# Kernel optimization log

Measured on AMD Instinct MI355X. Metric: run time of the kernel, lower is better.

Reference implementation:

```python
"""Hybrid chunk-causal streaming-encoder trunk: 4 layers of parallel head groups.

Each layer is one sub-layer with a single mixer:
  x <- x + g(c) * W_out( concat[ FoX(h) * silu(gate_fox), MLA(h) * silu(gate_mla) ] )
  h  = RMSNorm(x) * (1 + scale(c)) + shift(c)
The FoX group holds 8 forgetting-attention heads and the MLA group holds 8
multi-head latent attention heads. One combined input projection feeds both groups
and one output projection merges them. A final RMSNorm closes the trunk.

Inputs:
  x         (BATCH, SEQ, D_MODEL) float32   residual stream
  c         (BATCH, D_MODEL)      float32   per-sequence conditioning vector
  positions (BATCH, SEQ)          int32     absolute frame positions (stream offset + index)
  per-layer parameters stacked on a leading DEPTH axis, plus final_g (D_MODEL,)
Output:
  (BATCH, SEQ, D_MODEL)
"""
import jax, jax.numpy as jnp
from jax import lax
import numpy as np

D_MODEL = 1024
BATCH = 8
SEQ = 4096
DEPTH = 4

CHUNK = 64
Q_BLOCK = 128

D_MIX = D_MODEL
FOX_HEADS = 8
FOX_HEAD_DIM = 64
FOX_W = FOX_HEADS * FOX_HEAD_DIM
MLA_HEADS = 8
MLA_NOPE = 64
MLA_ROPE = 32
MLA_V = 64
MLA_W = MLA_HEADS * MLA_V
Q_LORA = 256
KV_LORA = 128
ROPE_THETA = 10000.0
EPS = 1e-6

IN_SIZES = (FOX_W, FOX_W, FOX_W, FOX_HEADS, FOX_W,
            Q_LORA, KV_LORA, MLA_ROPE, MLA_W)
N_IN = FOX_W * 4 + FOX_HEADS + Q_LORA + KV_LORA + MLA_ROPE + MLA_W


def rms_norm(x, g):
    xf = x.astype(jnp.float32)
    y = xf * lax.rsqrt(jnp.mean(xf * xf, axis=-1, keepdims=True) + EPS) * g.astype(jnp.float32)
    return y.astype(x.dtype)


def to_blocks(a):
    b, s = a.shape[0], a.shape[1]
    return a.reshape((b, s // Q_BLOCK, Q_BLOCK) + a.shape[2:]).swapaxes(0, 1)


def from_blocks(a):
    nb, b, qb = a.shape[0], a.shape[1], a.shape[2]
    return a.swapaxes(0, 1).reshape((b, nb * qb) + a.shape[3:])


def apply_rope(t, cos, sin):
    tf = t.astype(jnp.float32)
    t1, t2 = jnp.split(tf, 2, axis=-1)
    out = jnp.concatenate([t1 * cos - t2 * sin, t2 * cos + t1 * sin], axis=-1)
    return out.astype(t.dtype)


def fox_attention(q, k, v, log_f):
    """Forgetting attention. q,k,v (B,S,H,Dh); log_f (B,S,H) float32.
    logit[t,s] = q_t.k_s / sqrt(Dh) + sum_{s<j<=t} log f_j, for s <= t (per-frame causal)."""
    s_len = q.shape[1]
    cum = jnp.cumsum(log_f, axis=1)
    cum_k = cum.transpose(0, 2, 1)
    key_idx = jnp.arange(s_len)
    scale = FOX_HEAD_DIM ** -0.5

    def block(args):
        qb, cum_qb, start = args
        s = jnp.einsum('bqhd,bkhd->bhqk', qb, k, preferred_element_type=jnp.float32) * scale
        s = s + cum_qb.transpose(0, 2, 1)[..., None] - cum_k[:, :, None, :]
        q_idx = start + jnp.arange(Q_BLOCK)
        mask = key_idx[None, :] <= q_idx[:, None]
        p = jax.nn.softmax(jnp.where(mask, s, -jnp.inf), axis=-1)
        return jnp.einsum('bhqk,bkhd->bqhd', p.astype(v.dtype), v)

    starts = jnp.arange(s_len // Q_BLOCK, dtype=jnp.int32) * Q_BLOCK
    out = lax.map(block, (to_blocks(q), to_blocks(cum), starts))
    return from_blocks(out)


def mla_attention(q_nope, q_rope, k_nope, k_rope, v):
    """Latent attention with decoupled rotary key, block-causal over CHUNK-sized chunks.
    q_nope/k_nope (B,S,H,NOPE); q_rope (B,S,H,ROPE); k_rope (B,S,ROPE) shared; v (B,S,H,V)."""
    s_len = q_nope.shape[1]
    key_chunk = jnp.arange(s_len) // CHUNK
    scale = (MLA_NOPE + MLA_ROPE) ** -0.5

    def block(args):
        qn, qr, start = args
        s = jnp.einsum('bqhd,bkhd->bhqk', qn, k_nope, preferred_element_type=jnp.float32)
        s = s + jnp.einsum('bqhr,bkr->bhqk', qr, k_rope, preferred_element_type=jnp.float32)
        q_chunk = (start + jnp.arange(Q_BLOCK)) // CHUNK
        mask = key_chunk[None, :] <= q_chunk[:, None]
        p = jax.nn.softmax(jnp.where(mask, s * scale, -jnp.inf), axis=-1)
        return jnp.einsum('bhqk,bkhd->bqhd', p.astype(v.dtype), v)

    starts = jnp.arange(s_len // Q_BLOCK, dtype=jnp.int32) * Q_BLOCK
    out = lax.map(block, (to_blocks(q_nope), to_blocks(q_rope), starts))
    return from_blocks(out)


def setup_inputs(seed: int = 0) -> dict:
    key = jax.random.key(seed)
    ks = jax.random.split(key, 16)
    f32 = jnp.float32
    x = jax.random.normal(ks[0], (BATCH, SEQ, D_MODEL), f32)
    c = jax.random.normal(ks[1], (BATCH, D_MODEL), f32)
    offset = jax.random.randint(ks[2], (BATCH,), 0, 16, dtype=jnp.int32) * CHUNK
    positions = (offset[:, None] + jnp.arange(SEQ, dtype=jnp.int32)[None, :]).astype(jnp.int32)
    norm_g = 1.0 + 0.02 * jax.random.normal(ks[3], (DEPTH, D_MODEL), f32)
    w_ada = 0.5 * jax.random.normal(ks[4], (DEPTH, D_MODEL, 3 * D_MODEL), f32) * D_MODEL ** -0.5
    b_ada = 0.02 * jax.random.normal(ks[5], (DEPTH, 3 * D_MODEL), f32)
    w_in = jax.random.normal(ks[6], (DEPTH, D_MODEL, N_IN), f32) * D_MODEL ** -0.5
    b_f = jax.random.uniform(ks[7], (DEPTH, FOX_HEADS), f32, 1.0, 4.0)
    q_norm_g = 1.0 + 0.02 * jax.random.normal(ks[8], (DEPTH, Q_LORA), f32)
    w_uq = jax.random.normal(ks[9], (DEPTH, Q_LORA, MLA_HEADS * (MLA_NOPE + MLA_ROPE)), f32) * Q_LORA ** -0.5
    kv_norm_g = 1.0 + 0.02 * jax.random.normal(ks[10], (DEPTH, KV_LORA), f32)
    w_ukv = jax.random.normal(ks[11], (DEPTH, KV_LORA, MLA_HEADS * (MLA_NOPE + MLA_V)), f32) * KV_LORA ** -0.5
    w_out = jax.random.normal(ks[12], (DEPTH, D_MIX, D_MODEL), f32) * D_MIX ** -0.5
    final_g = 1.0 + 0.02 * jax.random.normal(ks[13], (D_MODEL,), f32)
    return {"x": x, "c": c, "positions": positions, "norm_g": norm_g, "w_ada": w_ada,
            "b_ada": b_ada, "w_in": w_in, "b_f": b_f, "q_norm_g": q_norm_g, "w_uq": w_uq,
            "kv_norm_g": kv_norm_g, "w_ukv": w_ukv, "w_out": w_out, "final_g": final_g}


def reference(x, c, positions, norm_g, w_ada, b_ada, w_in, b_f, q_norm_g, w_uq,
              kv_norm_g, w_ukv, w_out, final_g):
    b, s_len, _ = x.shape
    splits = [int(i) for i in np.cumsum(IN_SIZES)[:-1]]

    inv_freq = 1.0 / (ROPE_THETA ** (jnp.arange(0, MLA_ROPE, 2, dtype=jnp.float32) / MLA_ROPE))
    ang = positions.astype(jnp.float32)[..., None] * inv_freq
    cos, sin = jnp.cos(ang), jnp.sin(ang)

    c_act = jax.nn.silu(c)
    for l in range(DEPTH):
        mod = c_act @ w_ada[l] + b_ada[l]
        shift, scale, gate = jnp.split(mod, 3, axis=-1)
        h = rms_norm(x, norm_g[l]) * (1.0 + scale[:, None, :]) + shift[:, None, :]

        z = h @ w_in[l]
        fq, fk, fv, ff, fg, q_lat, kv_lat, k_r, mg = jnp.split(z, splits, axis=-1)

        log_f = jax.nn.log_sigmoid(ff.astype(jnp.float32) + b_f[l].astype(jnp.float32))
        y_fox = fox_attention(fq.reshape(b, s_len, FOX_HEADS, FOX_HEAD_DIM),
                              fk.reshape(b, s_len, FOX_HEADS, FOX_HEAD_DIM),
                              fv.reshape(b, s_len, FOX_HEADS, FOX_HEAD_DIM), log_f)
        y_fox = y_fox.reshape(b, s_len, FOX_W) * jax.nn.silu(fg)

        q = (rms_norm(q_lat, q_norm_g[l]) @ w_uq[l]).reshape(b, s_len, MLA_HEADS, MLA_NOPE + MLA_ROPE)
        q_nope, q_rope = q[..., :MLA_NOPE], q[..., MLA_NOPE:]
        q_rope = apply_rope(q_rope, cos[:, :, None, :], sin[:, :, None, :])
        kv = (rms_norm(kv_lat, kv_norm_g[l]) @ w_ukv[l]).reshape(b, s_len, MLA_HEADS, MLA_NOPE + MLA_V)
        k_nope, v = kv[..., :MLA_NOPE], kv[..., MLA_NOPE:]
        k_rope = apply_rope(k_r, cos, sin)
        y_mla = mla_attention(q_nope, q_rope, k_nope, k_rope, v)
        y_mla = y_mla.reshape(b, s_len, MLA_W) * jax.nn.silu(mg)

        y = jnp.concatenate([y_fox, y_mla], axis=-1) @ w_out[l]
        x = x + gate[:, None, :] * y

    return rms_norm(x, final_g)
```

## Files before the change

### kernel.hip

```cpp
#include <hip/hip_runtime.h>
#include <hip/hip_cooperative_groups.h>
#include <cstdio>
#include <cstdint>
#include <cmath>
namespace cg = cooperative_groups;
__device__ __forceinline__ int otid(int wave_s) { int l; asm volatile("v_mbcnt_lo_u32_b32 %0, -1, 0\n\tv_mbcnt_hi_u32_b32 %0, -1, %0" : "=v"(l)); int w = wave_s; asm volatile("" : "+s"(w)); return (w << 6) | l; }
namespace pg8 {
#define PG8_LAS __attribute__((address_space(3)))
typedef unsigned short bf16_t;
typedef short bf16x8 __attribute__((ext_vector_type(8)));
typedef float f32x4 __attribute__((ext_vector_type(4)));
typedef unsigned u32x4 __attribute__((ext_vector_type(4)));
constexpr int BM = 256, BK = 64, HALF = 128, HTB = HALF * BK * 2  , STAGE_BYTES = 8 * HTB, NXCD = 8, WGM = 8;

__host__ __device__ __forceinline__ int lds_byte(int r, int c) { const int st = (r >> 4) * 2 + (c >> 5), rr = r & 15, cc = c & 31, ob = rr * 64 + cc * 2; return st * 1024 + (ob ^ (((ob >> 9) & 1) << 5)); }
__host__ __device__ __forceinline__ void stage_rc(int b, int& R, int& C) { const int st = b / 1024, sb = b % 1024, swz = sb ^ (((sb >> 9) & 1) << 5); R = (st >> 1) * 16 + swz / 64; C = (st & 1) * 32 + (swz % 64) / 2; }
__host__ __device__ __forceinline__ int perm32(int rho) { const int n = rho >> 4, i = rho & 15; return 8 * (i >> 2) + 4 * n + (i & 3); }

struct Unit { int pm, pn; };
struct Gemm { const bf16_t* A; const bf16_t* Bt; int M, N, K; };

struct StaticOrder {
    int nM, nN, nwg, G, c;
    __host__ __device__ void init(int M, int N, int G_, int c_) { nM = M / BM; nN = N / BM; nwg = nM * nN; G = G_; c = c_; }
// ... 189 lines not shown
    for (;;) {
        sum = 0u; cnt = 0u; mine = 0u;
#pragma unroll
        for (unsigned j = 0; j < 16; ++j) { const unsigned c = xb_ld(&bar[XB_XCNT(j)]); sum += c; cnt += (c > 0u) ? 1u : 0u; mine = (j == x) ? c : mine; }
        if (sum == G) break;
        __builtin_amdgcn_s_sleep(1);
        if ((++sp & 255u) == 0u) { if (xb_ld(&bar[XB_TMO])) break; if (sp > XB_SPIN_CAP) { atomicAdd(&bar[XB_TMO], 1u); break; } }
    }
    nloc = mine > 0u ? mine : 1u; nx = cnt > 0u ? cnt : 1u;
}
__device__ __forceinline__ void xcd_barrier(unsigned* bar, volatile LAS unsigned* st, int tid) {
    asm volatile("s_waitcnt vmcnt(0)" ::: "memory");
    __syncthreads();
    if (tid == 0) {
        const unsigned x = xb_xcc_id();
        __builtin_amdgcn_s_waitcnt(0);
        unsigned nloc = st[0], nx = st[1];
        if (nloc == 0u) { xcd_barrier_complete(bar, x, nloc, nx); st[0] = nloc; st[1] = nx; }
        const unsigned old = xb_add(&bar[XB_XSUB(x)], 1u);
        const unsigned gen = old / nloc;
        if (old + 1u == (gen + 1u) * nloc) {
            __builtin_amdgcn_fence(__ATOMIC_RELEASE, "agent");
            asm volatile("s_waitcnt vmcnt(0)" ::: "memory");
            const unsigned og = xb_add(&bar[XB_TOP], 1u);
            const unsigned tg = og / nx;
            if (og + 1u == (tg + 1u) * nx) xb_add(&bar[XB_TOPGEN], 1u);
            else XB_SPIN(xb_ld(&bar[XB_TOPGEN]) == tg, bar);
            __builtin_amdgcn_fence(__ATOMIC_ACQUIRE, "agent");
            xb_add(&bar[XB_XGEN(x)], 1u);
            asm volatile("s_waitcnt vmcnt(0)" ::: "memory");
        } else {
            XB_SPIN(xb_ld(&bar[XB_XGEN(x)]) == gen, bar);
            __builtin_amdgcn_fence(__ATOMIC_ACQUIRE, "agent");
            asm volatile("s_waitcnt vmcnt(0)" ::: "memory");
        }
    }
    __syncthreads();
}

using pg8::Unit;
struct EpiIn {
    static constexpr bool PERM = false, AFTER_DRAIN = false;
    unsigned char* ws; const float* BF;
    __device__ __forceinline__ void operator()(const f32x4 (&acc)[2][2][4][2], const Unit& u, int wr, int wc, int fr, int fq) const {
        const int row0 = u.pm * 256 + wr * 64 + fr;
        bf16_t* QF = (bf16_t*)(ws + WS_QF); bf16_t* GATE = (bf16_t*)(ws + WS_GATE); bf16_t* QLAT = (bf16_t*)(ws + WS_QLAT); bf16_t* KVLAT = (bf16_t*)(ws + WS_KVLAT); bf16_t* KR = (bf16_t*)(ws + WS_KR);
        float* LOGF = (float*)(ws + WS_LOGF); float* SSQQ = (float*)(ws + WS_SSQQ); float* SSQK = (float*)(ws + WS_SSQK); const float* COS = (const float*)(ws + WS_COS); const float* SIN = (const float*)(ws + WS_SIN);
        if (u.pn == 8) {
#pragma unroll
            for (int ai = 0; ai < 2; ++ai)
#pragma unroll
                for (int m = 0; m < 4; ++m) {
                    float s = 0.f;
#pragma unroll
                    for (int bj = 0; bj < 2; ++bj)
#pragma unroll
                        for (int n = 0; n < 2; ++n) { const f32x4 x = acc[ai][bj][m][n]; s += (x[0] * x[0] + x[1] * x[1]) + (x[2] * x[2] + x[3] * x[3]); }
                    s += shx(s, 16, fq * 16 + fr); s += shx(s, 32, fq * 16 + fr);
                    if (fq == 0) SSQQ[(size_t)(row0 + ai * 128 + m * 16) * 4 + wc] = s;
                }
        } else if (u.pn == 9) {
#pragma unroll
            for (int ai = 0; ai < 2; ++ai)
#pragma unroll
                for (int m = 0; m < 4; ++m) {
                    float s = 0.f;
#pragma unroll
                    for (int n = 0; n < 2; ++n) { const f32x4 x = acc[ai][0][m][n]; s += (x[0] * x[0] + x[1] * x[1]) + (x[2] * x[2] + x[3] * x[3]); }
                    s += shx(s, 16, fq * 16 + fr); s += shx(s, 32, fq * 16 + fr);
                    if (fq == 0) SSQK[(size_t)(row0 + ai * 128 + m * 16) * 4 + wc] = s;
                }
        }
#pragma unroll
        for (int bj = 0; bj < 2; ++bj) {
            const int gcol = u.pn * 256 + bj * 128 + wc * 32;
            if (gcol < 1536) {
                const int seg = gcol >> 9; bf16_t* base = QF + (size_t)seg * ((WS_KF - WS_QF) / 2); const float sc = seg == 0 ? C2F : 1.f; const int c0 = (gcol & 511) + 4 * fq;
#pragma unroll
                for (int ai = 0; ai < 2; ++ai)
#pragma unroll
                    for (int m = 0; m < 4; ++m) { bf16_t* rp = base + (size_t)(row0 + ai * 128 + m * 16) * 512 + c0;
#pragma unroll
                        for (int n = 0; n < 2; ++n) *(u32x2*)(rp + 16 * n) = pk4(acc[ai][bj][m][n] * sc); }
            } else if (gcol < 2048 || (gcol >= 2464 && gcol < 2976)) {
                const int c0 = (gcol < 2048 ? gcol - 1536 : gcol - 2464 + 512) + 4 * fq;
#pragma unroll
                for (int ai = 0; ai < 2; ++ai)
#pragma unroll
                    for (int m = 0; m < 4; ++m) { bf16_t* rp = GATE + (size_t)(row0 + ai * 128 + m * 16) * 1024 + c0;
#pragma unroll
                        for (int n = 0; n < 2; ++n) *(u32x2*)(rp + 16 * n) = pk4(silu4(acc[ai][bj][m][n])); }
            } else if (gcol < 2304) {
                const int c0 = gcol - 2048 + 4 * fq;
#pragma unroll
                for (int ai = 0; ai < 2; ++ai)
#pragma unroll
                    for (int m = 0; m < 4; ++m) { bf16_t* rp = QLAT + (size_t)(row0 + ai * 128 + m * 16) * 256 + c0;
#pragma unroll
                        for (int n = 0; n < 2; ++n) *(u32x2*)(rp + 16 * n) = pk4(acc[ai][bj][m][n]); }
            } else if (gcol < 2432) {
                const int c0 = gcol - 2304 + 4 * fq;
#pragma unroll
                for (int ai = 0; ai < 2; ++ai)
#pragma unroll
                    for (int m = 0; m < 4; ++m) { bf16_t* rp = KVLAT + (size_t)(row0 + ai * 128 + m * 16) * 128 + c0;
#pragma unroll
                        for (int n = 0; n < 2; ++n) *(u32x2*)(rp + 16 * n) = pk4(acc[ai][bj][m][n]); }
            } else if (gcol < 2464) {
#pragma unroll
                for (int ai = 0; ai < 2; ++ai)
#pragma unroll
                    for (int m = 0; m < 4; ++m) { const size_t row = (size_t)(row0 + ai * 128 + m * 16);
                        const f32x4 cs = *(const f32x4*)(COS + row * 16 + 4 * fq), sn = *(const f32x4*)(SIN + row * 16 + 4 * fq);
                        const f32x4 t1 = acc[ai][bj][m][0], t2 = acc[ai][bj][m][1];
                        const f32x4 o1 = t1 * cs - t2 * sn, o2 = t2 * cs + t1 * sn;
                        bf16_t* rp = KR + row * 32 + 4 * fq; *(u32x2*)(rp) = pk4(o1); *(u32x2*)(rp + 16) = pk4(o2); if (m & 1) asm volatile("" ::: "memory"); }
            } else if (gcol == 2976) {
                if (fq < 2) {
                    const f32x4 bfv = *(const f32x4*)(BF + 4 * fq);
#pragma unroll
                    for (int ai = 0; ai < 2; ++ai)
#pragma unroll
                        for (int m = 0; m < 4; ++m) { const size_t row = (size_t)(row0 + ai * 128 + m * 16); const f32x4 v = acc[ai][bj][m][0] + bfv;
                            *(f32x4*)(LOGF + row * 8 + 4 * fq) = (f32x4){logsig_f(v[0]), logsig_f(v[1]), logsig_f(v[2]), logsig_f(v[3])}; }
                }
            }
        }
    }
};
struct EpiQ {
    static constexpr bool PERM = false, AFTER_DRAIN = false;
    unsigned char* ws;
    __device__ __forceinline__ void operator()(const f32x4 (&acc)[2][2][4][2], const Unit& u, int wr, int wc, int fr, int fq) const {
        const int row0 = u.pm * 256 + wr * 64 + fr;
        const float* SSQ = (const float*)(ws + WS_SSQQ); const float* COS = (const float*)(ws + WS_COS); const float* SIN = (const float*)(ws + WS_SIN); bf16_t* QM = (bf16_t*)(ws + WS_QM);
        float rs[2][4];
#pragma unroll
        for (int ai = 0; ai < 2; ++ai)
#pragma unroll
            for (int m = 0; m < 4; ++m) { const f32x4 s = *(const f32x4*)(SSQ + (size_t)(row0 + ai * 128 + m * 16) * 4); rs[ai][m] = rsqrtf(((s[0] + s[1]) + (s[2] + s[3])) * (1.f / 256.f) + EPS_) * C2M; }
#pragma unroll
        for (int bj = 0; bj < 2; ++bj) {
            const int gcol = u.pn * 256 + bj * 128 + wc * 32; const bool rope = ((gcol >> 5) % 3) == 2;
#pragma unroll
            for (int ai = 0; ai < 2; ++ai)
#pragma unroll
                for (int m = 0; m < 4; ++m) { const size_t row = (size_t)(row0 + ai * 128 + m * 16);
                    f32x4 v0 = acc[ai][bj][m][0] * rs[ai][m], v1 = acc[ai][bj][m][1] * rs[ai][m];
                    if (rope) { const f32x4 cs = *(const f32x4*)(COS + row * 16 + 4 * fq), sn = *(const f32x4*)(SIN + row * 16 + 4 * fq);
                        const f32x4 o1 = v0 * cs - v1 * sn, o2 = v1 * cs + v0 * sn; v0 = o1; v1 = o2; }
                    bf16_t* rp = QM + row * 768 + gcol + 4 * fq; *(u32x2*)(rp) = pk4(v0); *(u32x2*)(rp + 16) = pk4(v1); if (m & 1) asm volatile("" ::: "memory"); }
        }
    }
};
struct EpiKV {
    static constexpr bool PERM = false, AFTER_DRAIN = false;
    unsigned char* ws;
    __device__ __forceinline__ void operator()(const f32x4 (&acc)[2][2][4][2], const Unit& u, int wr, int wc, int fr, int fq) const {
        const int row0 = u.pm * 256 + wr * 64 + fr;
        const float* SSQ = (const float*)(ws + WS_SSQK); bf16_t* KM = (bf16_t*)(ws + WS_KM);
        float rs[2][4];
#pragma unroll
        for (int ai = 0; ai < 2; ++ai)
#pragma unroll
            for (int m = 0; m < 4; ++m) { const f32x4 s = *(const f32x4*)(SSQ + (size_t)(row0 + ai * 128 + m * 16) * 4); rs[ai][m] = rsqrtf(((s[0] + s[1]) + (s[2] + s[3])) * (1.f / 128.f) + EPS_); }
#pragma unroll
        for (int bj = 0; bj < 2; ++bj) {
            const int gcol = u.pn * 256 + bj * 128 + wc * 32; const int head = gcol >> 7, within = gcol & 127;
            bf16_t* base = KM + (within < 64 ? (size_t)0 : (size_t)((WS_VM - WS_KM) / 2)); const int c0 = head * 64 + (within & 63) + 4 * fq;
#pragma unroll
            for (int ai = 0; ai < 2; ++ai)
#pragma unroll
                for (int m = 0; m < 4; ++m) { bf16_t* rp = base + (size_t)(row0 + ai * 128 + m * 16) * 512 + c0;
#pragma unroll
                    for (int n = 0; n < 2; ++n) *(u32x2*)(rp + 16 * n) = pk4(acc[ai][bj][m][n] * rs[ai][m]); }
        }
    }
};
struct EpiOut {
    static constexpr bool PERM = false, AFTER_DRAIN = false;
    const float* XIN; float* XOUT; const float* MODG;
    __device__ __forceinline__ void operator()(const f32x4 (&acc)[2][2][4][2], const Unit& u, int wr, int wc, int fr, int fq) const {
        const int row0 = u.pm * 256 + wr * 64 + fr; const int b = (u.pm * 256) >> 12;
#pragma unroll
        for (int bj = 0; bj < 2; ++bj) {
            const int col = u.pn * 256 + bj * 128 + wc * 32 + 4 * fq;
            const f32x4 g0 = *(const f32x4*)(MODG + (size_t)b * 3072 + col), g1 = *(const f32x4*)(MODG + (size_t)b * 3072 + col + 16);
            f32x4 xi[2][4][2];
#pragma unroll
            for (int ai = 0; ai < 2; ++ai)
#pragma unroll
                for (int m = 0; m < 4; ++m) { const size_t off = (size_t)(row0 + ai * 128 + m * 16) * 1024 + col; xi[ai][m][0] = *(const f32x4*)(XIN + off); xi[ai][m][1] = *(const f32x4*)(XIN + off + 16); }
#pragma unroll
            for (int ai = 0; ai < 2; ++ai)
#pragma unroll
                for (int m = 0; m < 4; ++m) { const size_t off = (size_t)(row0 + ai * 128 + m * 16) * 1024 + col;
                    *(f32x4*)(XOUT + off) = xi[ai][m][0] + g0 * acc[ai][bj][m][0]; *(f32x4*)(XOUT + off + 16) = xi[ai][m][1] + g1 * acc[ai][bj][m][1]; }
            asm volatile("" ::: "memory");
        }
    }
};

__device__ __forceinline__ int crow(int r, int hi) { return (r & 3) + 8 * (r >> 2) + 4 * hi; }
__device__ __forceinline__ bf16x8 vtr2(const LAS unsigned char* p) {
    const v4i16_t lo = __builtin_amdgcn_ds_read_tr16_b64_v4i16((LAS v4i16_t*)p), hi = __builtin_amdgcn_ds_read_tr16_b64_v4i16((LAS v4i16_t*)(p + 512));
    return (bf16x8){lo[0], lo[1], lo[2], lo[3], hi[0], hi[1], hi[2], hi[3]};
}
constexpr int AT_KBUF = 13312, AT_OFF_V = 2 * AT_KBUF, AT_OFF_CK = AT_OFF_V + 2 * 8192, AT_OFF_WS = AT_OFF_CK + 512;

template <bool MLA>
__device__ __forceinline__ void attn_unit(LAS unsigned char* lds, int b, int h, int qb, unsigned char* ws, int wave_s) {
    constexpr int DQK = MLA ? 96 : 64, NDS = DQK / 16, KROW = MLA ? 208 : 144, QP = MLA ? 768 : 512;
    const bf16_t* Q = (const bf16_t*)(ws + (MLA ? WS_QM : WS_QF)); const bf16_t* K = (const bf16_t*)(ws + (MLA ? WS_KM : WS_KF)); const bf16_t* V = (const bf16_t*)(ws + (MLA ? WS_VM : WS_VF));
    const bf16_t* KRp = (const bf16_t*)(ws + WS_KR); const float* CUM = (const float*)(ws + WS_CUM); const bf16_t* GATE = (const bf16_t*)(ws + WS_GATE); bf16_t* Y = (bf16_t*)(ws + WS_H);
    const int tid = otid(wave_s), lane = tid & 63, r32 = lane & 31, hi = lane >> 5; const int wid = __builtin_amdgcn_readfirstlane(tid >> 6);
    const int par = 0;
    const int q0 = qb * 256, qw0 = q0 + wid * 32; const size_t rowbase = (size_t)b * SEQ;
    const int NT = q0 / 64 + 4;
    int t0 = 0;
    if (!MLA) {
        LAS int* tb = (LAS int*)(lds + AT_OFF_WS);
        if (wid == 0) {
            const unsigned* SB = (const unsigned*)(ws + WS_SB) + (size_t)(b * 8 + h) * 2;
            const float sb = sqrtf(__builtin_bit_cast(float, SB[0])) * sqrtf(__builtin_bit_cast(float, SB[1])) * 1.02f + 1.0f;
            const float* cb_ = CUM + (size_t)(b * 8 + h) * SEQ; const float c0 = cb_[q0];
            float Bd = -1e30f; if (lane < NT) Bd = 2.f * sb + c0 - cb_[64 * lane + 63];
            const unsigned long long mk = __ballot(Bd >= -160.f);
            int tmin = mk ? (int)__builtin_ctzll(mk) : 0;
            tmin &= ~1; if (tmin > NT - 4) tmin = NT - 4;
            if (lane == 0) *tb = tmin;
        }
        __syncthreads();
        t0 = __builtin_amdgcn_readfirstlane(*tb);
    }
    bf16x8 qr[NDS];
    { const bf16_t* qp = Q + (rowbase + qw0 + r32) * QP + h * DQK + hi * 8;
#pragma unroll
      for (int ds = 0; ds < NDS; ++ds) qr[ds] = *(const bf16x8*)(qp + ds * 16); }
    const int krow = tid >> 3, kch = tid & 7;
    const bf16_t* kgu = K + rowbase * 512 + h * 64; const unsigned koff = (unsigned)(krow * 512 + kch * 8); const int kdst = krow * KROW + kch * 16;
    const bf16_t* krgu = KRp + rowbase * 32; const unsigned kroff = (unsigned)((tid >> 2) * 32 + (tid & 3) * 8); const int krdst = (tid >> 2) * KROW + 128 + (tid & 3) * 16;
    const int vdh = tid >> 8, vrow = (tid >> 2) & 63, vc4 = tid & 3;
    const bf16_t* vgu = V + rowbase * 512 + h * 64; const unsigned voff = (unsigned)(vrow * 512 + vdh * 32 + vc4 * 8); const int vdst = AT_OFF_V + vdh * 4096 + vrow * 64 + vc4 * 16;
    const float* ckgu = CUM + (size_t)(b * 8 + h) * SEQ; const unsigned ckoff = (unsigned)(tid & 63);
    u32x4 kreg, krreg = (u32x4){0u, 0u, 0u, 0u}, vreg; float ckreg = 0.f;
#define AT_LOADK(t) do { kreg = *(const u32x4*)(kgu + (size_t)(t) * 64 * 512 + koff); \
        if (MLA) { if (tid < 256) krreg = *(const u32x4*)(krgu + (size_t)(t) * 64 * 32 + kroff); } else { if (tid < 64) ckreg = -ckgu[(size_t)(t) * 64 + ckoff]; } } while (0)
#define AT_STOREK(bf) do { *(LAS u32x4*)(lds + (bf) * AT_KBUF + kdst) = kreg; \
        if (MLA) { if (tid < 256) *(LAS u32x4*)(lds + (bf) * AT_KBUF + krdst) = krreg; } else { if (tid < 64) *(LAS float*)(lds + AT_OFF_CK + (bf) * 256 + tid * 4) = ckreg; } } while (0)
#define AT_LOADV(t) do { vreg = *(const u32x4*)(vgu + (size_t)(t) * 64 * 512 + voff); } while (0)
#define AT_STOREV(bf) do { *(LAS u32x4*)(lds + (bf) * 8192 + vdst) = vreg; } while (0)
    float mhat = -1e30f, lsum = 0.f; f32x16 o0 = {}, o1 = {};
    const int vb = AT_OFF_V + ((lane >> 4) & 1) * 32 + (lane & 3) * 8 + (4 * hi + ((lane & 15) >> 2)) * 64;
#define AT_QK(P0, P1, t_, MASKOK) do { const int bf_ = (t_) & 1; \
        if (!MLA) { _Pragma("unroll") for (int g = 0; g < 4; ++g) { const f32x4 c0 = *(const LAS f32x4*)(lds + AT_OFF_CK + bf_ * 256 + (8 * g + 4 * hi) * 4), c1 = *(const LAS f32x4*)(lds + AT_OFF_CK + bf_ * 256 + (32 + 8 * g + 4 * hi) * 4); \
                _Pragma("unroll") for (int e = 0; e < 4; ++e) { P0[4 * g + e] = c0[e]; P1[4 * g + e] = c1[e]; } } } \
        else { P0 = (f32x16){}; P1 = (f32x16){}; } \
        const LAS unsigned char* kb_ = lds + bf_ * AT_KBUF + r32 * KROW + hi * 16; \
        _Pragma("unroll") for (int ds = 0; ds < NDS; ++ds) { \
            const bf16x8 kf0 = *(const LAS bf16x8*)(kb_ + ds * 32), kf1 = *(const LAS bf16x8*)(kb_ + 32 * KROW + ds * 32); \
            P0 = __builtin_amdgcn_mfma_f32_32x32x16_bf16(kf0, qr[ds], P0, 0, 0, 0); \
            P1 = __builtin_amdgcn_mfma_f32_32x32x16_bf16(kf1, qr[ds], P1, 0, 0, 0); } \
        if (MASKOK && !MLA && (t_) * 64 + 63 > qw0) { const int q_ = qw0 + r32; \
            _Pragma("unroll") for (int r = 0; r < 16; ++r) { const int kv = (t_) * 64 + crow(r, hi); if (kv > q_) P0[r] = -INFINITY; if (kv + 32 > q_) P1[r] = -INFINITY; } } } while (0)
#define AT_QKF(P0, P1, t_, MASKOK) do { const int bf_ = (t_) & 1; \
        if (!MLA) { _Pragma("unroll") for (int g = 0; g < 4; ++g) { const f32x4 c0 = *(const LAS f32x4*)(lds + AT_OFF_CK + bf_ * 256 + (8 * g + 4 * hi) * 4), c1 = *(const LAS f32x4*)(lds + AT_OFF_CK + bf_ * 256 + (32 + 8 * g + 4 * hi) * 4); \
                _Pragma("unroll") for (int e = 0; e < 4; ++e) { P0[4 * g + e] = c0[e]; P1[4 * g + e] = c1[e]; } } } \
        else { P0 = (f32x16){}; P1 = (f32x16){}; } \
        const LAS unsigned char* kb_ = lds + bf_ * AT_KBUF + r32 * KROW + hi * 16; \
        _Pragma("unroll") for (int hb = 0; hb < 2; ++hb) { bf16x8 kf_[NDS]; \
            _Pragma("unroll") for (int d2 = 0; d2 < NDS / 2; ++d2) { const int ds = hb * (NDS / 2) + d2; kf_[2 * d2] = *(const LAS bf16x8*)(kb_ + ds * 32); kf_[2 * d2 + 1] = *(const LAS bf16x8*)(kb_ + 32 * KROW + ds * 32); } \
            __builtin_amdgcn_sched_barrier(0); \
            _Pragma("unroll") for (int d2 = 0; d2 < NDS / 2; ++d2) { const int ds = hb * (NDS / 2) + d2; \
                P0 = __builtin_amdgcn_mfma_f32_32x32x16_bf16(kf_[2 * d2], qr[ds], P0, 0, 0, 0); \
                P1 = __builtin_amdgcn_mfma_f32_32x32x16_bf16(kf_[2 * d2 + 1], qr[ds], P1, 0, 0, 0); } } \
        if (MASKOK && !MLA && (t_) * 64 + 63 > qw0) { const int q_ = qw0 + r32; \
            _Pragma("unroll") for (int r = 0; r < 16; ++r) { const int kv = (t_) * 64 + crow(r, hi); if (kv > q_) P0[r] = -INFINITY; if (kv + 32 > q_) P1[r] = -INFINITY; } } } while (0)
#define AT_SMPV(P0, P1, t_) do { const int bf_ = (t_) & 1; \
        float ra = fmaxf(fmaxf(P0[0], P0[1]), P1[0]), rb = fmaxf(fmaxf(P0[2], P0[3]), P1[1]); ra = fmaxf(fmaxf(ra, P1[2]), P1[3]); \
        _Pragma("unroll") for (int r = 4; r < 16; r += 4) { ra = fmaxf(fmaxf(ra, P0[r]), P0[r + 1]); rb = fmaxf(fmaxf(rb, P0[r + 2]), P0[r + 3]); ra = fmaxf(fmaxf(ra, P1[r]), P1[r + 1]); rb = fmaxf(fmaxf(rb, P1[r + 2]), P1[r + 3]); } \
        float rm = fmaxf(ra, rb); { auto rr = __builtin_amdgcn_permlane32_swap(__float_as_uint(rm), __float_as_uint(rm), false, false); rm = fmaxf(__uint_as_float(rr[0]), __uint_as_float(rr[1])); } \
        if (__any(rm > mhat + 16.f)) { \
            const float mnew = fmaxf(mhat, rm), alpha = __builtin_amdgcn_exp2f(mhat - mnew); \
            lsum *= alpha; mhat = mnew; \
            _Pragma("unroll") for (int r = 0; r < 16; ++r) { o0[r] *= alpha; o1[r] *= alpha; } } \
        float sacc = 0.f; \
        _Pragma("unroll") for (int r = 0; r < 16; ++r) { P0[r] = __builtin_amdgcn_exp2f(P0[r] - mhat); P1[r] = __builtin_amdgcn_exp2f(P1[r] - mhat); sacc += P0[r] + P1[r]; } \
        lsum += sacc; \
        u32x4 pw[4]; \
        _Pragma("unroll") for (int s = 0; s < 2; ++s) { \
            pw[s]     = (u32x4){cvtpk_s(P0[8 * s], P0[8 * s + 1]), cvtpk_s(P0[8 * s + 2], P0[8 * s + 3]), cvtpk_s(P0[8 * s + 4], P0[8 * s + 5]), cvtpk_s(P0[8 * s + 6], P0[8 * s + 7])}; \
            pw[2 + s] = (u32x4){cvtpk_s(P1[8 * s], P1[8 * s + 1]), cvtpk_s(P1[8 * s + 2], P1[8 * s + 3]), cvtpk_s(P1[8 * s + 4], P1[8 * s + 5]), cvtpk_s(P1[8 * s + 6], P1[8 * s + 7])}; } \
        const LAS unsigned char* vp_ = lds + vb + bf_ * 8192; \
        _Pragma("unroll") for (int s = 0; s < 4; ++s) { \
            const bf16x8 pa = __builtin_bit_cast(bf16x8, pw[s]); \
            const bf16x8 v0 = vtr2(vp_ + s * 1024), v1 = vtr2(vp_ + 4096 + s * 1024); \
            o0 = __builtin_amdgcn_mfma_f32_32x32x16_bf16(v0, pa, o0, 0, 0, 0); \
            o1 = __builtin_amdgcn_mfma_f32_32x32x16_bf16(v1, pa, o1, 0, 0, 0); } } while (0)
#define AT_STEP(PAR, C0, C1, N0, N1, t_) do { \
        if ((t_) + 2 < NT) AT_LOADK((t_) + 2); if ((t_) + 1 < NT) AT_LOADV((t_) + 1); \
        const bool actN_ = ((t_) + 1 < NT) && (((t_) + 1) * 64 <= qw0), actC_ = ((t_) * 64 <= qw0); \
        __builtin_amdgcn_sched_barrier(0); \
        if (PAR == 0) { if (actN_) AT_QK(N0, N1, (t_) + 1, true); if (actC_) AT_SMPV(C0, C1, t_); } \
        else          { if (actC_) AT_SMPV(C0, C1, t_); if (actN_) AT_QK(N0, N1, (t_) + 1, true); } \
        __builtin_amdgcn_sched_barrier(0); \
        if ((t_) + 2 < NT) AT_STOREK((t_) & 1); if ((t_) + 1 < NT) AT_STOREV(((t_) + 1) & 1); \
        __syncthreads(); } while (0)
#define AT_STEADY(PAR, C0, C1, N0, N1, t_) do { \
        AT_LOADK((t_) + 2); AT_LOADV((t_) + 1); \
        __builtin_amdgcn_sched_barrier(0); \
        if (PAR == 0) { AT_QKF(N0, N1, (t_) + 1, false); AT_SMPV(C0, C1, t_); } \
        else          { AT_SMPV(C0, C1, t_); AT_QK(N0, N1, (t_) + 1, false); \
            _Pragma("unroll") for (int i_ = 0; i_ < 2 * NDS; ++i_) { __builtin_amdgcn_sched_group_barrier(0x002, 12, 0); __builtin_amdgcn_sched_group_barrier(0x008, 1, 0); } } \
        __builtin_amdgcn_sched_barrier(0); \
        AT_STOREK((t_) & 1); AT_STOREV(((t_) + 1) & 1); \
        __syncthreads(); } while (0)
    f32x16 sa0, sa1, sb0, sb1;
    __syncthreads();
    AT_LOADK(t0); AT_LOADV(t0); AT_STOREK(0); AT_STOREV(0); AT_LOADK(t0 + 1); AT_STOREK(1);
    __syncthreads();
    AT_QK(sa0, sa1, t0, true);
// ... 33 lines not shown
    const int nblk = Ndst / 32, kb = item / nblk, nb = item % nblk, k0 = 64 * kb, n0 = 32 * nb;
    const int nd = n0 + (lane & 31); int ns = nd; bool valid = true;
    if (MODE == 1) { if (nd < 1536) ns = nd; else if (nd < 2976) ns = nd + 8; else if (nd < 2984) ns = nd - 1440; else { ns = 0; valid = false; } }
#pragma unroll 32
    for (int i = 0; i < 32; ++i) { const int kk = 2 * i + (lane >> 5); float v = valid ? W[(size_t)(k0 + kk) * Nsrc + ns] : 0.f; if (kscale) v *= kscale[k0 + kk]; scr[kk * 33 + (lane & 31)] = v; }
    LDS_WAIT();
    const int c = lane & 7;
#pragma unroll
    for (int j = 0; j < 4; ++j) { const int n = (lane >> 3) + 8 * j; const LAS float* s = scr + (8 * c) * 33 + n;
        u32x4 o; o.x = pk2(s[0 * 33], s[1 * 33]); o.y = pk2(s[2 * 33], s[3 * 33]); o.z = pk2(s[4 * 33], s[5 * 33]); o.w = pk2(s[6 * 33], s[7 * 33]);
        *(u32x4*)(WT + (size_t)(n0 + n) * K + k0 + 8 * c) = o; }
    LDS_WAIT();
}

struct Args { const void* in[14]; float* out; unsigned char* ws; };

__global__ void __launch_bounds__(512) mk_fwd(Args args) {
    extern __shared__ __attribute__((aligned(16))) unsigned char smem[];
    LAS unsigned char* lds = (LAS unsigned char*)smem;
    cg::grid_group grid = cg::this_grid();
    const int wave_s = __builtin_amdgcn_readfirstlane((int)threadIdx.x >> 6);
    const int G = gridDim.x, bx = blockIdx.x, NGW = G * 8;
    unsigned char* ws = args.ws; float* X = args.out;
    float* MOD = (float*)(ws + WS_MOD);
    unsigned* bar = (unsigned*)ws;
    volatile LAS unsigned* bst = (volatile LAS unsigned*)(lds + 131072);
    { const int t0 = otid(wave_s); if (t0 < 2) bst[t0] = 0u; __syncthreads(); if (t0 == 0) (void)xb_add(&bar[XB_XCNT(xb_xcc_id())], 1u); }
#define GRID_BAR() xcd_barrier(bar, bst, otid(wave_s))

    {
        const int tid = otid(wave_s), lane = tid & 63; const int wave = __builtin_amdgcn_readfirstlane(tid >> 6); const int gw = bx * 8 + wave;
        const float* c_in = (const float*)args.in[1]; const int* pos_in = (const int*)args.in[2];
        const float* w_ada = (const float*)args.in[4]; const float* b_ada = (const float*)args.in[5];
        const float* w_in = (const float*)args.in[6]; const float* q_norm_g = (const float*)args.in[8];
        const float* w_uq = (const float*)args.in[9]; const float* kv_norm_g = (const float*)args.in[10]; const float* w_ukv = (const float*)args.in[11];
        const float* w_out = (const float*)args.in[12];
        bf16_t* WIN = (bf16_t*)(ws + WS_WIN); bf16_t* WOUT = (bf16_t*)(ws + WS_WOUT); bf16_t* WUQ = (bf16_t*)(ws + WS_WUQ); bf16_t* WUKV = (bf16_t*)(ws + WS_WUKV);
        float* COS = (float*)(ws + WS_COS); float* SIN = (float*)(ws + WS_SIN);
        for (int unit = bx; unit < DEPTH * 48; unit += G) {
            LAS float* cact = (LAS float*)lds; LAS float* red = (LAS float*)(lds + 32768);
            const int l = unit / 48, n = (unit % 48) * 64 + lane;
            for (int i = tid; i < NB * DM; i += 512) cact[i] = silu_f(c_in[i]);
            __syncthreads();
            float a[8];
#pragma unroll
            for (int b = 0; b < 8; ++b) a[b] = 0.f;
            const float* wp = w_ada + ((size_t)l * DM + 128 * wave) * 3072 + n;
#pragma unroll 16
            for (int kk = 0; kk < 128; ++kk) { const float wv = wp[(size_t)kk * 3072];
#pragma unroll
                for (int b = 0; b < 8; ++b) a[b] += cact[b * DM + 128 * wave + kk] * wv; }
#pragma unroll
            for (int b = 0; b < 8; ++b) red[(wave * 8 + b) * 64 + lane] = a[b];
            __syncthreads();
            { float s = b_ada[l * 3072 + n];
#pragma unroll
              for (int w2 = 0; w2 < 8; ++w2) s += red[(w2 * 8 + wave) * 64 + lane];
              MOD[(size_t)(l * 8 + wave) * 3072 + n] = s; }
            __syncthreads();
        }
        { LAS float* scr = (LAS float*)(lds + 49152) + wave * (64 * 33);
          constexpr int I_IN = 16 * 96, I_OUT = 16 * 32, I_UQ = 4 * 24, I_UKV = 2 * 32, I_L = I_IN + I_OUT + I_UQ + I_UKV;
          for (int it = gw; it < DEPTH * I_L; it += NGW) {
              const int l = it / I_L; int r = it % I_L;
              if (r < I_IN) { transpose_item<1>(w_in + (size_t)l * DM * NIN, DM, NIN, NINP, WIN + (size_t)l * NINP * DM, nullptr, scr, r, lane); continue; } r -= I_IN;
              if (r < I_OUT) { transpose_item<0>(w_out + (size_t)l * DM * DM, DM, DM, DM, WOUT + (size_t)l * DM * DM, nullptr, scr, r, lane); continue; } r -= I_OUT;
              if (r < I_UQ) { transpose_item<0>(w_uq + (size_t)l * 256 * 768, 256, 768, 768, WUQ + (size_t)l * 768 * 256, q_norm_g + l * 256, scr, r, lane); continue; } r -= I_UQ;
              transpose_item<0>(w_ukv + (size_t)l * 128 * 1024, 128, 1024, 1024, WUKV + (size_t)l * 1024 * 128, kv_norm_g + l * 128, scr, r, lane);
          } }
        for (int idx = bx * 512 + tid; idx < MTOK * 16; idx += G * 512) {
            const int tok = idx >> 4, i = idx & 15;
            const float inv = 1.0f / powf(10000.0f, (float)(2 * i) * (1.0f / 32.0f));
            const float ang = (float)pos_in[tok] * inv; float sn, cs; sincosf(ang, &sn, &cs);
            COS[idx] = cs; SIN[idx] = sn;
        }
    }

    grid.sync();
    for (int l = 0; l <= DEPTH; ++l) {
        if (l > 0) GRID_BAR();
        {
            const int tid = otid(wave_s), lane = tid & 63; const int wave = __builtin_amdgcn_readfirstlane(tid >> 6); const int gw = bx * 8 + wave;
            const bool fin = (l == DEPTH);
            const float* xs = (l == 0) ? (const float*)args.in[0] : X; const float* gsrc = fin ? (const float*)args.in[13] : (const float*)args.in[3] + l * DM;
            bf16_t* H = (bf16_t*)(ws + WS_H);
            for (int r0 = gw * 16; r0 < MTOK; r0 += NGW * 16) {
                const int b = r0 >> 12;
                f32x4 gs[4], sh[4];
#pragma unroll
                for (int j = 0; j < 4; ++j) { const int col = 4 * lane + 256 * j; const f32x4 g = *(const f32x4*)(gsrc + col);
                    if (fin) { gs[j] = g; sh[j] = (f32x4){0.f, 0.f, 0.f, 0.f}; }
                    else { const f32x4 sc = *(const f32x4*)(MOD + (size_t)(l * 8 + b) * 3072 + 1024 + col); gs[j] = g * (sc + 1.0f); sh[j] = *(const f32x4*)(MOD + (size_t)(l * 8 + b) * 3072 + col); } }
                for (int rr = 0; rr < 16; ++rr) {
                    const size_t row = (size_t)(r0 + rr);
                    f32x4 v[4]; float ss = 0.f;
#pragma unroll
                    for (int j = 0; j < 4; ++j) { v[j] = *(const f32x4*)(xs + row * DM + 4 * lane + 256 * j); ss += (v[j][0] * v[j][0] + v[j][1] * v[j][1]) + (v[j][2] * v[j][2] + v[j][3] * v[j][3]); }
                    const float rstd = rsqrtf(wave_sum(ss, lane) * (1.f / DM) + EPS_);
                    if (fin) {
#pragma unroll
                        for (int j = 0; j < 4; ++j) *(f32x4*)(X + row * DM + 4 * lane + 256 * j) = v[j] * rstd * gs[j];
                    } else {
#pragma unroll
                        for (int j = 0; j < 4; ++j) *(u32x2*)(H + row * DM + 4 * lane + 256 * j) = pk4(v[j] * rstd * gs[j] + sh[j]);
                    }
                }
            }
        }
        if (l == DEPTH) break;
        GRID_BAR();
        {
            if (bx == 0) { const int t_ = otid(wave_s); if (t_ < 128) ((unsigned*)(ws + WS_SB))[t_] = 0u; }
            pg8::Gemm g{(const bf16_t*)(ws + WS_H), (const bf16_t*)(ws + WS_WIN) + (size_t)l * NINP * DM, MTOK, NINP, DM}; pg8::StaticOrder S; S.init(MTOK, NINP, G, bx);
            EpiIn E{ws, (const float*)args.in[7] + l * 8};
            pg8::gemm_phase<EpiIn, pg8::StaticOrder, true, true>(lds, g, S, E, wave_s);
        }
        GRID_BAR();
        {
            const int tid = otid(wave_s), lane = tid & 63; const int wave = __builtin_amdgcn_readfirstlane(tid >> 6);
            const float* LOGF = (const float*)(ws + WS_LOGF); float* CUM = (float*)(ws + WS_CUM);
            for (int u = bx; u < 256; u += G) {
                const int bh = u >> 2, qt = u & 3; LAS float* red = (LAS float*)lds;
                const size_t r0 = (size_t)(bh >> 3) * SEQ + qt * 1024 + 2 * tid;
                float qm = 0.f, km = 0.f;
#pragma unroll
                for (int r = 0; r < 2; ++r) {
                    const bf16_t* qp = (const bf16_t*)(ws + WS_QF) + (r0 + r) * 512 + (bh & 7) * 64; const bf16_t* kp = (const bf16_t*)(ws + WS_KF) + (r0 + r) * 512 + (bh & 7) * 64;
                    float qs = 0.f, ks = 0.f;
#pragma unroll
                    for (int c = 0; c < 8; ++c) { const u32x4 a = *(const u32x4*)(qp + 8 * c), k4 = *(const u32x4*)(kp + 8 * c);
#pragma unroll
                        for (int e = 0; e < 4; ++e) { const float a0 = __builtin_bit_cast(float, a[e] << 16), a1 = __builtin_bit_cast(float, a[e] & 0xffff0000u), b0 = __builtin_bit_cast(float, k4[e] << 16), b1 = __builtin_bit_cast(float, k4[e] & 0xffff0000u);
                            qs += a0 * a0 + a1 * a1; ks += b0 * b0 + b1 * b1; } }
                    qm = fmaxf(qm, qs); km = fmaxf(km, ks);
                }
#pragma unroll
                for (int o = 1; o < 64; o <<= 1) { qm = fmaxf(qm, shx(qm, o, lane)); km = fmaxf(km, shx(km, o, lane)); }
                if (lane == 0) { red[2 * wave] = qm; red[2 * wave + 1] = km; }
                __syncthreads();
                if (tid == 0) { float a = 0.f, c = 0.f;
                    for (int w2 = 0; w2 < 8; ++w2) { a = fmaxf(a, red[2 * w2]); c = fmaxf(c, red[2 * w2 + 1]); }
                    unsigned* SB = (unsigned*)(ws + WS_SB) + (size_t)bh * 2;
                    __hip_atomic_fetch_max(SB, __builtin_bit_cast(unsigned, a), __ATOMIC_RELAXED, __HIP_MEMORY_SCOPE_AGENT); __hip_atomic_fetch_max(SB + 1, __builtin_bit_cast(unsigned, c), __ATOMIC_RELAXED, __HIP_MEMORY_SCOPE_AGENT); }
                __syncthreads();
            }
            for (int u = bx; u < 64; u += G) {
                LAS float* wsum = (LAS float*)lds;
                const float* lf = LOGF + (size_t)(u >> 3) * SEQ * 8 + (u & 7);
                float v[8]; float s = 0.f;
#pragma unroll
                for (int i = 0; i < 8; ++i) { s += lf[(size_t)(8 * tid + i) * 8]; v[i] = s; }
                float incl = s;
#pragma unroll
                for (int off = 1; off < 64; off <<= 1) { const float t = shup(incl, off, lane); if (lane >= off) incl += t; }
                if (lane == 63) wsum[wave] = incl;
                __syncthreads();
                float base = 0.f;
                for (int w2 = 0; w2 < wave; ++w2) base += wsum[w2];
                const float excl = base + incl - s;
#pragma unroll
                for (int i = 0; i < 8; ++i) CUM[(size_t)u * SEQ + 8 * tid + i] = (excl + v[i]) * LOG2E;
                __syncthreads();
            }
        }
        { pg8::Gemm g{(const bf16_t*)(ws + WS_QLAT), (const bf16_t*)(ws + WS_WUQ) + (size_t)l * 768 * 256, MTOK, 768, 256}; pg8::StaticOrder S; S.init(MTOK, 768, G, bx);
          EpiQ E{ws};
          pg8::gemm_phase<EpiQ, pg8::StaticOrder, true, true>(lds, g, S, E, wave_s); }
        __syncthreads();
        { pg8::Gemm g{(const bf16_t*)(ws + WS_KVLAT), (const bf16_t*)(ws + WS_WUKV) + (size_t)l * 1024 * 128, MTOK, 1024, 128}; pg8::StaticOrder S; S.init(MTOK, 1024, G, bx);
          EpiKV E{ws};
          pg8::gemm_phase<EpiKV, pg8::StaticOrder, true, true>(lds, g, S, E, wave_s); }
        GRID_BAR();
        {
            unsigned* ctr = bar + CTR_WORD + 64 * l;
            LAS int* ub = (LAS int*)(lds + 131072 + 64);
            for (;;) {
                const int tq = otid(wave_s);
                __syncthreads();
                if (tq == 0) *ub = (int)__hip_atomic_fetch_add(ctr, 1u, __ATOMIC_RELAXED, __HIP_MEMORY_SCOPE_AGENT);
                __syncthreads();
                const int u = __builtin_amdgcn_readfirstlane(*ub);
                if (u >= 2048) break;
                const int r = u & 1023, qb = 15 - (r >> 6), bh = r & 63;
                if (u < 1024) attn_unit<true>(lds, bh >> 3, bh & 7, qb, ws, wave_s);
                else attn_unit<false>(lds, bh >> 3, bh & 7, qb, ws, wave_s);
            }
        }
        GRID_BAR();
        {
            pg8::Gemm g{(const bf16_t*)(ws + WS_H), (const bf16_t*)(ws + WS_WOUT) + (size_t)l * DM * DM, MTOK, DM, DM}; pg8::StaticOrder S; S.init(MTOK, DM, G, bx);
            EpiOut E{l == 0 ? (const float*)args.in[0] : X, X, MOD + (size_t)l * 8 * 3072 + 2048};
            pg8::gemm_phase<EpiOut, pg8::StaticOrder, true, true>(lds, g, S, E, wave_s);
        }
    }
}

extern "C" void kernel_launch(void* const* d_in, const int* in_sizes, int n_in, void* d_out, int out_size, void* d_ws, size_t ws_size, hipStream_t stream) {
    static int grid = 0;
    if (grid == 0) {
        if (n_in != 14 || out_size != MTOK * DM || ws_size < WS_END) { fprintf(stderr, "kernel_launch: unexpected shapes (n_in %d, out %d, ws %zu)\n", n_in, out_size, ws_size); grid = -1; return; }
        int dev = 0, cus = 0, per_cu = 0;
        (void)hipGetDevice(&dev); (void)hipDeviceGetAttribute(&cus, hipDeviceAttributeMultiprocessorCount, dev);
        (void)hipFuncSetAttribute((const void*)mk_fwd, hipFuncAttributeMaxDynamicSharedMemorySize, LDS_BYTES);
        if (hipOccupancyMaxActiveBlocksPerMultiprocessor(&per_cu, (const void*)mk_fwd, 512, LDS_BYTES) != hipSuccess || per_cu < 1) per_cu = 1;
        (void)hipGetLastError();
        grid = cus * per_cu;
    }
    if (grid < 0) return;
    (void)hipMemsetAsync(d_ws, 0, 16384, stream);
    Args a{};
    for (int i = 0; i < 14; ++i) a.in[i] = d_in[i];
    a.out = (float*)d_out; a.ws = (unsigned char*)d_ws;
    void* kargs[] = {&a};
    hipError_t e = hipLaunchCooperativeKernel((const void*)mk_fwd, dim3(grid), dim3(512), kargs, LDS_BYTES, stream);
    if (e != hipSuccess) fprintf(stderr, "cooperative launch failed: %s (grid %d)\n", hipGetErrorString(e), grid);
}
```

Before: 3.648 ms.

## Fuse FoX q/k norm-max reduction into input GEMM epilogue

Computes the per-row squared norms of the FoX q and k heads in the input-projection GEMM epilogue from the fp32 accumulators. It reduces them to a per-(batch, head) maximum with atomics, split across two 32-column halves that are summed later. This removes a separate pass that re-read the Q and K activations from global memory after the GEMM. The Q register load in the attention unit is also moved ahead of the skip-bound computation to overlap its latency. The bound now uses unrounded fp32 values instead of bf16, and summing per-half maxima gives an upper bound that is looser but still valid. The extra epilogue work and atomics add cost to the GEMM.

```diff
diff --git a/kernel.hip b/kernel.hip
--- a/kernel.hip
+++ b/kernel.hip
@@ -295,6 +295,17 @@
                     for (int m = 0; m < 4; ++m) { bf16_t* rp = base + (size_t)(row0 + ai * 128 + m * 16) * 512 + c0;
 #pragma unroll
                         for (int n = 0; n < 2; ++n) *(u32x2*)(rp + 16 * n) = pk4(acc[ai][bj][m][n] * sc); }
+                if (seg < 2) {
+                    const int ln = fq * 16 + fr; float mx = 0.f;
+#pragma unroll
+                    for (int ai = 0; ai < 2; ++ai)
+#pragma unroll
+                        for (int m = 0; m < 4; ++m) { const f32x4 a = acc[ai][bj][m][0] * sc, c = acc[ai][bj][m][1] * sc;
+                            float s = ((a[0] * a[0] + a[1] * a[1]) + (a[2] * a[2] + a[3] * a[3])) + ((c[0] * c[0] + c[1] * c[1]) + (c[2] * c[2] + c[3] * c[3]));
+                            s += shx(s, 16, ln); s += shx(s, 32, ln); mx = fmaxf(mx, s); }
+                    mx = fmaxf(mx, shx(mx, 1, ln)); mx = fmaxf(mx, shx(mx, 2, ln)); mx = fmaxf(mx, shx(mx, 4, ln)); mx = fmaxf(mx, shx(mx, 8, ln));
+                    if (ln == 0) __hip_atomic_fetch_max((unsigned*)(ws + WS_SB) + ((((u.pm * 256) >> 12) * 8 + ((gcol & 511) >> 6)) * 2 + seg) * 2 + ((gcol >> 5) & 1), __builtin_bit_cast(unsigned, mx), __ATOMIC_RELAXED, __HIP_MEMORY_SCOPE_AGENT);
+                }
             } else if (gcol < 2048 || (gcol >= 2464 && gcol < 2976)) {
                 const int c0 = (gcol < 2048 ? gcol - 1536 : gcol - 2464 + 512) + 4 * fq;
 #pragma unroll
@@ -430,12 +441,16 @@
     const int par = 0;
     const int q0 = qb * 256, qw0 = q0 + wid * 32; const size_t rowbase = (size_t)b * SEQ;
     const int NT = q0 / 64 + 4;
+    bf16x8 qr[NDS];
+    { const bf16_t* qp = Q + (rowbase + qw0 + r32) * QP + h * DQK + hi * 8;
+#pragma unroll
+      for (int ds = 0; ds < NDS; ++ds) qr[ds] = *(const bf16x8*)(qp + ds * 16); }
     int t0 = 0;
     if (!MLA) {
         LAS int* tb = (LAS int*)(lds + AT_OFF_WS);
         if (wid == 0) {
-            const unsigned* SB = (const unsigned*)(ws + WS_SB) + (size_t)(b * 8 + h) * 2;
-            const float sb = sqrtf(__builtin_bit_cast(float, SB[0])) * sqrtf(__builtin_bit_cast(float, SB[1])) * 1.02f + 1.0f;
+            const unsigned* SB = (const unsigned*)(ws + WS_SB) + (size_t)(b * 8 + h) * 4;
+            const float sb = sqrtf(__builtin_bit_cast(float, SB[0]) + __builtin_bit_cast(float, SB[1])) * sqrtf(__builtin_bit_cast(float, SB[2]) + __builtin_bit_cast(float, SB[3])) * 1.02f + 1.0f;
             const float* cb_ = CUM + (size_t)(b * 8 + h) * SEQ; const float c0 = cb_[q0];
             float Bd = -1e30f; if (lane < NT) Bd = 2.f * sb + c0 - cb_[64 * lane + 63];
             const unsigned long long mk = __ballot(Bd >= -160.f);
@@ -446,10 +461,6 @@
         __syncthreads();
         t0 = __builtin_amdgcn_readfirstlane(*tb);
     }
-    bf16x8 qr[NDS];
-    { const bf16_t* qp = Q + (rowbase + qw0 + r32) * QP + h * DQK + hi * 8;
-#pragma unroll
-      for (int ds = 0; ds < NDS; ++ds) qr[ds] = *(const bf16x8*)(qp + ds * 16); }
     const int krow = tid >> 3, kch = tid & 7;
     const bf16_t* kgu = K + rowbase * 512 + h * 64; const unsigned koff = (unsigned)(krow * 512 + kch * 8); const int kdst = krow * KROW + kch * 16;
     const bf16_t* krgu = KRp + rowbase * 32; const unsigned kroff = (unsigned)((tid >> 2) * 32 + (tid & 3) * 8); const int krdst = (tid >> 2) * KROW + 128 + (tid & 3) * 16;
@@ -649,6 +660,7 @@
         {
             const int tid = otid(wave_s), lane = tid & 63; const int wave = __builtin_amdgcn_readfirstlane(tid >> 6); const int gw = bx * 8 + wave;
             const bool fin = (l == DEPTH);
+            if (bx == 0 && tid < 256) ((unsigned*)(ws + WS_SB))[tid] = 0u;
             const float* xs = (l == 0) ? (const float*)args.in[0] : X; const float* gsrc = fin ? (const float*)args.in[13] : (const float*)args.in[3] + l * DM;
             bf16_t* H = (bf16_t*)(ws + WS_H);
             for (int r0 = gw * 16; r0 < MTOK; r0 += NGW * 16) {
@@ -677,7 +689,6 @@
         if (l == DEPTH) break;
         GRID_BAR();
         {
-            if (bx == 0) { const int t_ = otid(wave_s); if (t_ < 128) ((unsigned*)(ws + WS_SB))[t_] = 0u; }
             pg8::Gemm g{(const bf16_t*)(ws + WS_H), (const bf16_t*)(ws + WS_WIN) + (size_t)l * NINP * DM, MTOK, NINP, DM}; pg8::StaticOrder S; S.init(MTOK, NINP, G, bx);
             EpiIn E{ws, (const float*)args.in[7] + l * 8};
             pg8::gemm_phase<EpiIn, pg8::StaticOrder, true, true>(lds, g, S, E, wave_s);
@@ -686,31 +697,6 @@
         {
             const int tid = otid(wave_s), lane = tid & 63; const int wave = __builtin_amdgcn_readfirstlane(tid >> 6);
             const float* LOGF = (const float*)(ws + WS_LOGF); float* CUM = (float*)(ws + WS_CUM);
-            for (int u = bx; u < 256; u += G) {
-                const int bh = u >> 2, qt = u & 3; LAS float* red = (LAS float*)lds;
-                const size_t r0 = (size_t)(bh >> 3) * SEQ + qt * 1024 + 2 * tid;
-                float qm = 0.f, km = 0.f;
-#pragma unroll
-                for (int r = 0; r < 2; ++r) {
-                    const bf16_t* qp = (const bf16_t*)(ws + WS_QF) + (r0 + r) * 512 + (bh & 7) * 64; const bf16_t* kp = (const bf16_t*)(ws + WS_KF) + (r0 + r) * 512 + (bh & 7) * 64;
-                    float qs = 0.f, ks = 0.f;
-#pragma unroll
-                    for (int c = 0; c < 8; ++c) { const u32x4 a = *(const u32x4*)(qp + 8 * c), k4 = *(const u32x4*)(kp + 8 * c);
-#pragma unroll
-                        for (int e = 0; e < 4; ++e) { const float a0 = __builtin_bit_cast(float, a[e] << 16), a1 = __builtin_bit_cast(float, a[e] & 0xffff0000u), b0 = __builtin_bit_cast(float, k4[e] << 16), b1 = __builtin_bit_cast(float, k4[e] & 0xffff0000u);
-                            qs += a0 * a0 + a1 * a1; ks += b0 * b0 + b1 * b1; } }
-                    qm = fmaxf(qm, qs); km = fmaxf(km, ks);
-                }
-#pragma unroll
-                for (int o = 1; o < 64; o <<= 1) { qm = fmaxf(qm, shx(qm, o, lane)); km = fmaxf(km, shx(km, o, lane)); }
-                if (lane == 0) { red[2 * wave] = qm; red[2 * wave + 1] = km; }
-                __syncthreads();
-                if (tid == 0) { float a = 0.f, c = 0.f;
-                    for (int w2 = 0; w2 < 8; ++w2) { a = fmaxf(a, red[2 * w2]); c = fmaxf(c, red[2 * w2 + 1]); }
-                    unsigned* SB = (unsigned*)(ws + WS_SB) + (size_t)bh * 2;
-                    __hip_atomic_fetch_max(SB, __builtin_bit_cast(unsigned, a), __ATOMIC_RELAXED, __HIP_MEMORY_SCOPE_AGENT); __hip_atomic_fetch_max(SB + 1, __builtin_bit_cast(unsigned, c), __ATOMIC_RELAXED, __HIP_MEMORY_SCOPE_AGENT); }
-                __syncthreads();
-            }
             for (int u = bx; u < 64; u += G) {
                 LAS float* wsum = (LAS float*)lds;
                 const float* lf = LOGF + (size_t)(u >> 3) * SEQ * 8 + (u & 7);
```

New measurement: 3.586 ms. About the same (-1.7%).
